# Kernel tuning notes

Measured on AMD Instinct MI355X. Metric: run time of the kernel, lower is better.

## Reference

```python
import jax, jax.numpy as jnp
from jax import lax
import numpy as np

D_MODEL = 1024
BATCH = 2
SEQ = 8192
DEPTH = 1
DEC_BATCH = 128
DEC_SEQ = 8
PAST_LEN = 2048
PAGE_SIZE = 128

D_MIX = D_MODEL
HG_HEADS = 8
HG_DK = 64
HG_DV = 64
HG_QK = HG_HEADS * HG_DK
HG_WIDTH = HG_HEADS * HG_DV
HG_CHUNK = 64
SB_HEADS = 8
SB_DH = 64
SB_WIDTH = SB_HEADS * SB_DH
SB_QBLOCK = 128
SB_SCALE = SB_DH ** -0.5
SB_BIAS_INIT = -7.0
N_MEM = 256
CA_HEADS = 4
CA_DH = D_MODEL // CA_HEADS
D_FF = 2816
CONV_W = 3
RMS_EPS = 1e-6
D_IN = 2 * HG_QK + 2 * HG_WIDTH + 3 * SB_WIDTH


def rmsnorm(x, g):
    xf = x.astype(jnp.float32)
    y = xf * lax.rsqrt(jnp.mean(xf * xf, axis=-1, keepdims=True) + RMS_EPS)
    return (y * g.astype(jnp.float32)).astype(x.dtype)


def hgrn2_recurrence(q, logf, k, v, s0, chunk):
    n, t, h, dk = q.shape
    dv = v.shape[-1]
    nc = t // chunk

    def to_chunks(a):
        return a.reshape(n, nc, chunk, h, a.shape[-1]).transpose(1, 0, 2, 3, 4)

    causal = jnp.tril(jnp.ones((chunk, chunk), dtype=bool))[None, :, :, None, None]

    def step(s, inp):
        qc, lfc, kc, vc = inp
        b = jnp.cumsum(lfc, axis=1)
        o_inter = jnp.einsum('nthk,nhkv->nthv', qc * jnp.exp(b), s)
        diff = jnp.where(causal, b[:, :, None] - b[:, None, :], 0.0)
        decay = jnp.where(causal, jnp.exp(diff), 0.0)
        att = jnp.einsum('nthk,ntshk,nshk->nhts', qc, decay, kc)
        o_intra = jnp.einsum('nhts,nshv->nthv', att, vc)
        b_last = b[:, -1]
        s_new = jnp.exp(b_last)[..., None] * s + jnp.einsum(
            'nshk,nshv->nhkv', kc * jnp.exp(b_last[:, None] - b), vc)
        return s_new, o_inter + o_intra

    s_t, o = lax.scan(step, s0, (to_chunks(q), to_chunks(logf), to_chunks(k), to_chunks(v)))
    return o.transpose(1, 0, 2, 3, 4).reshape(n, t, h, dv), s_t


def sb_attend(q, k, v, bias, q_pos, k_pos):
    z = jnp.einsum('nqhd,nkhd->nhqk', q.astype(jnp.float32), k.astype(jnp.float32)) * SB_SCALE
    z = z + bias.astype(jnp.float32)[None, :, None, None]
    strict = (k_pos[None, :] < q_pos[:, None])[None, None]
    c = jnp.where(strict, jax.nn.log_sigmoid(-z), 0.0)
    later = lax.cumsum(c, axis=3, reverse=True) - c
    a = jnp.where(strict, jnp.exp(jax.nn.log_sigmoid(z) + later), 0.0)
    return jnp.einsum('nhqk,nkhd->nqhd', a, v.astype(jnp.float32))


def stick_breaking(q, k, v, bias, q_offset):
    n, t, h, d = q.shape
    qb = min(SB_QBLOCK, t)
    nb = t // qb
    k_pos = jnp.arange(k.shape[1])

    def one_block(i):
        q_blk = lax.dynamic_slice_in_dim(q, i * qb, qb, axis=1)
        q_pos = q_offset + i * qb + jnp.arange(qb)
        return sb_attend(q_blk, k, v, bias, q_pos, k_pos)

    o = lax.map(one_block, jnp.arange(nb))
    return o.transpose(1, 0, 2, 3, 4).reshape(n, t, h, d)


def token_mix(h, p, lb, s0, past_k, past_v, chunk):
    n, t, _ = h.shape
    f32 = jnp.float32
    proj = h @ p['w_in']
    sizes = [HG_QK, HG_QK, HG_WIDTH, HG_WIDTH, SB_WIDTH, SB_WIDTH, SB_WIDTH]
    cuts = [int(c) for c in np.cumsum(sizes)[:-1]]
    hq, hf, hi, hgate, sq, sk, sv = jnp.split(proj, cuts, axis=-1)
    q = hq.reshape(n, t, HG_HEADS, HG_DK).astype(f32)
    f = lb + (1.0 - lb) * jax.nn.sigmoid(hf.reshape(n, t, HG_HEADS, HG_DK).astype(f32))
    vin = hi.reshape(n, t, HG_HEADS, HG_DV).astype(f32)
    o_hg, s_t = hgrn2_recurrence(q, jnp.log(f), 1.0 - f, vin, s0.astype(f32), chunk)
    o_hg = o_hg * lax.rsqrt(jnp.mean(o_hg * o_hg, axis=-1, keepdims=True) + RMS_EPS)
    o_hg = o_hg.reshape(n, t, HG_WIDTH) * p['hg_norm'].astype(f32) * jax.nn.silu(hgate.astype(f32))
    qs = sq.reshape(n, t, SB_HEADS, SB_DH)
    ks = sk.reshape(n, t, SB_HEADS, SB_DH)
    vs = sv.reshape(n, t, SB_HEADS, SB_DH)
    if past_k is None:
        keys, vals, offset = ks, vs, 0
    else:
        keys = jnp.concatenate([past_k.astype(ks.dtype), ks], axis=1)
        vals = jnp.concatenate([past_v.astype(vs.dtype), vs], axis=1)
        offset = past_k.shape[1]
    o_sb = stick_breaking(qs, keys, vals, p['sb_bias'], offset).reshape(n, t, SB_WIDTH)
    mixed = jnp.concatenate([o_hg, o_sb], axis=-1).astype(h.dtype) @ p['w_o']
    return mixed, s_t, ks, vs


def cross_attend(h, mk, mv, p):
    n, t, _ = h.shape
    q = (h @ p['w_cq']).reshape(n, t, CA_HEADS, CA_DH)
    s = jnp.einsum('nthd,nmhd->nhtm', q.astype(jnp.float32), mk.astype(jnp.float32)) * (CA_DH ** -0.5)
    pr = jax.nn.softmax(s, axis=-1)
    o = jnp.einsum('nhtm,nmhd->nthd', pr, mv.astype(jnp.float32))
    return o.reshape(n, t, CA_HEADS * CA_DH).astype(h.dtype) @ p['w_co']


def conv_ffn(h, p, buf):
    t = h.shape[1]
    u = h @ p['w_up']
    ext = jnp.concatenate([buf.astype(u.dtype), u], axis=1)
    c = p['conv_b'] + sum(p['conv_w'][j] * ext[:, j:j + t] for j in range(CONV_W))
    gate, val = jnp.split(c, 2, axis=-1)
    y = (jax.nn.gelu(gate, approximate=True) * val) @ p['w_down']
    return y, ext[:, t:]


def layer_forward(x, p, lb, s0, past_k, past_v, buf, mk, mv, chunk):
    mixed, s_t, k_new, v_new = token_mix(rmsnorm(x, p['g_mix_pre']), p, lb, s0, past_k, past_v, chunk)
    x = x + rmsnorm(mixed, p['g_mix_post'])
    x = x + rmsnorm(cross_attend(rmsnorm(x, p['g_ca_pre']), mk, mv, p), p['g_ca_post'])
    y, buf_new = conv_ffn(rmsnorm(x, p['g_ffn_pre']), p, buf)
    x = x + rmsnorm(y, p['g_ffn_post'])
    return x, s_t, k_new, v_new, buf_new


def memory_kv(mem, g, w_ck, w_cv):
    n = mem.shape[0]
    mn = rmsnorm(mem, g)
    mk = (mn @ w_ck).reshape(n, N_MEM, CA_HEADS, CA_DH)
    mv = (mn @ w_cv).reshape(n, N_MEM, CA_HEADS, CA_DH)
    return mk, mv


def setup_inputs(seed: int = 0) -> dict:
    key = jax.random.key(seed)
    ks = jax.random.split(key, 32)
    f32 = jnp.float32

    def nrm(k, shape, scale):
        return jax.random.normal(k, shape, f32) * scale

    def gain(k, shape):
        return 1.0 + 0.1 * jax.random.normal(k, shape, f32)

    n_pages = PAST_LEN // PAGE_SIZE
    n_pool = (DEC_BATCH * n_pages * 5) // 4
    perm = jax.random.permutation(ks[0], n_pool)
    page_table = perm[:DEC_BATCH * n_pages].reshape(DEC_BATCH, n_pages).astype(jnp.int32)
    return {
        'x_prompt': nrm(ks[1], (BATCH, SEQ, D_MODEL), 1.0),
        'x_sample': nrm(ks[2], (DEC_BATCH, DEC_SEQ, D_MODEL), 1.0),
        'cache_sb_k': nrm(ks[3], (DEPTH, n_pool, PAGE_SIZE, SB_HEADS, SB_DH), 1.0),
        'cache_sb_v': nrm(ks[4], (DEPTH, n_pool, PAGE_SIZE, SB_HEADS, SB_DH), 1.0),
        'state_hgrn': nrm(ks[5], (DEPTH, DEC_BATCH, HG_HEADS, HG_DK, HG_DV), 0.5),
        'state_ffn_conv': nrm(ks[6], (DEPTH, DEC_BATCH, CONV_W - 1, 2 * D_FF), 1.0),
        'cache_mem_k': nrm(ks[7], (DEPTH, DEC_BATCH, N_MEM, CA_HEADS, CA_DH), 1.0),
        'cache_mem_v': nrm(ks[8], (DEPTH, DEC_BATCH, N_MEM, CA_HEADS, CA_DH), 1.0),
        'page_table': page_table,
        'mem_prompt': nrm(ks[9], (BATCH, N_MEM, D_MODEL), 1.0),
        'w_in': nrm(ks[10], (DEPTH, D_MODEL, D_IN), D_MODEL ** -0.5),
        'hg_norm': gain(ks[11], (DEPTH, HG_WIDTH)),
        'hg_lb': nrm(ks[12], (DEPTH + 1, HG_QK), 0.5),
        'sb_bias': SB_BIAS_INIT + nrm(ks[29], (DEPTH, SB_HEADS), 0.5),
        'w_o': nrm(ks[13], (DEPTH, D_MIX, D_MODEL), D_MIX ** -0.5),
        'g_mix_pre': gain(ks[14], (DEPTH, D_MODEL)),
        'g_mix_post': gain(ks[15], (DEPTH, D_MODEL)),
        'g_ca_pre': gain(ks[16], (DEPTH, D_MODEL)),
        'g_ca_post': gain(ks[17], (DEPTH, D_MODEL)),
        'g_mem': gain(ks[18], (DEPTH, D_MODEL)),
        'w_cq': nrm(ks[19], (DEPTH, D_MODEL, D_MODEL), D_MODEL ** -0.5),
        'w_ck': nrm(ks[20], (DEPTH, D_MODEL, D_MODEL), D_MODEL ** -0.5),
        'w_cv': nrm(ks[21], (DEPTH, D_MODEL, D_MODEL), D_MODEL ** -0.5),
        'w_co': nrm(ks[22], (DEPTH, D_MODEL, D_MODEL), D_MODEL ** -0.5),
        'g_ffn_pre': gain(ks[23], (DEPTH, D_MODEL)),
        'g_ffn_post': gain(ks[24], (DEPTH, D_MODEL)),
        'w_up': nrm(ks[25], (DEPTH, D_MODEL, 2 * D_FF), D_MODEL ** -0.5),
        'conv_w': nrm(ks[26], (DEPTH, CONV_W, 2 * D_FF), CONV_W ** -0.5),
        'conv_b': nrm(ks[27], (DEPTH, 2 * D_FF), 0.01),
        'w_down': nrm(ks[28], (DEPTH, D_FF, D_MODEL), D_FF ** -0.5),
    }


def reference(x_prompt, x_sample, cache_sb_k, cache_sb_v, state_hgrn, state_ffn_conv,
              cache_mem_k, cache_mem_v, page_table, mem_prompt,
              w_in, hg_norm, hg_lb, sb_bias, w_o, g_mix_pre, g_mix_post, g_ca_pre, g_ca_post, g_mem,
              w_cq, w_ck, w_cv, w_co, g_ffn_pre, g_ffn_post, w_up, conv_w, conv_b, w_down):
    n_prompt, seq_len, _ = x_prompt.shape
    n_dec, dec_len, _ = x_sample.shape
    n_pages = page_table.shape[1]
    past_len = n_pages * PAGE_SIZE
    lower_bounds = jnp.cumsum(jax.nn.softmax(hg_lb.astype(jnp.float32), axis=0), axis=0)

    yp, ys = x_prompt, x_sample
    kp_l, vp_l, sp_l, bp_l, mkp_l, mvp_l = [], [], [], [], [], []
    ks_l, vs_l, ss_l, bs_l = [], [], [], []
    for l in range(DEPTH):
        p = {'w_in': w_in[l], 'hg_norm': hg_norm[l], 'sb_bias': sb_bias[l], 'w_o': w_o[l],
             'g_mix_pre': g_mix_pre[l], 'g_mix_post': g_mix_post[l],
             'g_ca_pre': g_ca_pre[l], 'g_ca_post': g_ca_post[l],
             'w_cq': w_cq[l], 'w_co': w_co[l],
             'g_ffn_pre': g_ffn_pre[l], 'g_ffn_post': g_ffn_post[l],
             'w_up': w_up[l], 'conv_w': conv_w[l], 'conv_b': conv_b[l], 'w_down': w_down[l]}
        lb = lower_bounds[l].reshape(HG_HEADS, HG_DK)

        mk_p, mv_p = memory_kv(mem_prompt, g_mem[l], w_ck[l], w_cv[l])
        s0_p = jnp.zeros((n_prompt, HG_HEADS, HG_DK, HG_DV), jnp.float32)
        buf_p = jnp.zeros((n_prompt, CONV_W - 1, 2 * D_FF), x_prompt.dtype)
        yp, s_p, k_p, v_p, nb_p = layer_forward(yp, p, lb, s0_p, None, None, buf_p,
                                                mk_p, mv_p, min(HG_CHUNK, seq_len))

        past_k = cache_sb_k[l][page_table].reshape(n_dec, past_len, SB_HEADS, SB_DH)
        past_v = cache_sb_v[l][page_table].reshape(n_dec, past_len, SB_HEADS, SB_DH)
        ys, s_s, k_s, v_s, nb_s = layer_forward(ys, p, lb, state_hgrn[l], past_k, past_v,
                                                state_ffn_conv[l], cache_mem_k[l], cache_mem_v[l],
                                                dec_len)

        kp_l.append(k_p); vp_l.append(v_p); sp_l.append(s_p); bp_l.append(nb_p)
        mkp_l.append(mk_p); mvp_l.append(mv_p)
        ks_l.append(k_s); vs_l.append(v_s); ss_l.append(s_s); bs_l.append(nb_s)

    return (yp, ys,
            jnp.stack(kp_l), jnp.stack(vp_l), jnp.stack(sp_l), jnp.stack(bp_l),
            jnp.stack(mkp_l), jnp.stack(mvp_l),
            jnp.stack(ks_l), jnp.stack(vs_l), jnp.stack(ss_l), jnp.stack(bs_l))
```

## Files before the change

kernel.hip:

```cpp
#include <hip/hip_runtime.h>
#include <cstdio>
#include <cstdint>
namespace pg8 {
#define PG8_LAS __attribute__((address_space(3)))
typedef unsigned short bf16_t;
typedef short bf16x8 __attribute__((ext_vector_type(8)));
typedef float f32x4 __attribute__((ext_vector_type(4)));
typedef unsigned u32x4 __attribute__((ext_vector_type(4)));
constexpr int BM = 256, BK = 64, HALF = 128, HTB = HALF * BK * 2  , STAGE_BYTES = 8 * HTB, NXCD = 8, WGM = 8;

__host__ __device__ __forceinline__ int lds_byte(int r, int c) { const int st = (r >> 4) * 2 + (c >> 5), rr = r & 15, cc = c & 31, ob = rr * 64 + cc * 2; return st * 1024 + (ob ^ (((ob >> 9) & 1) << 5)); }
__host__ __device__ __forceinline__ void stage_rc(int b, int& R, int& C) { const int st = b / 1024, sb = b % 1024, swz = sb ^ (((sb >> 9) & 1) << 5); R = (st >> 1) * 16 + swz / 64; C = (st & 1) * 32 + (swz % 64) / 2; }
__host__ __device__ __forceinline__ int perm32(int rho) { const int n = rho >> 4, i = rho & 15; return 8 * (i >> 2) + 4 * n + (i & 3); }

struct Unit { int pm, pn; };
struct Gemm { const bf16_t* A; const bf16_t* Bt; int M, N, K; };

struct StaticOrder {
    int nM, nN, nwg, G, c;
    __host__ __device__ void init(int M, int N, int G_, int c_) { nM = M / BM; nN = N / BM; nwg = nM * nN; G = G_; c = c_; }
    __host__ __device__ bool next(int i, Unit& u) const {
        const long L = (long)i * G + c; if (L >= nwg) return false;
        int wgid = (int)L; { const int q = nwg / NXCD, r = nwg % NXCD, xcd = wgid % NXCD, off = wgid / NXCD; wgid = (xcd < r ? xcd * (q + 1) : r * (q + 1) + (xcd - r) * q) + off; }
        const int nig = WGM * nN, gid = wgid / nig, fm = gid * WGM, gsz = (nM - fm) < WGM ? (nM - fm) : WGM;
// ... 75 lines not shown
                for (int bj = 0; bj < 2; ++bj) {
                    const int col = col0 + bj * HALF;
                    const f32x4 v0 = acc[ai][bj][m][0], v1 = acc[ai][bj][m][1];
                    *(u32x4*)(dst + (size_t)row * 512 + col) = pk8(v0 * sc, v1 * sc);
                    if (fp) { float* f = row < 16384 ? fp + (size_t)row * 512 + col : fs + (size_t)(row - 16384) * 512 + col; *(f32x4*)f = v0; *(f32x4*)(f + 4) = v1; }
                }
            }
    }
};

struct EpiMemKV {
    static constexpr bool PERM = true, AFTER_DRAIN = false;
    bf16_t *MK, *MV; float *ok, *ov;
    __device__ __forceinline__ void operator()(const f32x4 (&acc)[2][2][4][2], const Unit& u, int wr, int wc, int fr, int fq) const {
        const int seg = u.pn >> 2;
        const int row0 = u.pm * BM + wr * 64 + fr, col0 = (u.pn & 3) * BM + wc * 32 + 8 * fq;
        bf16_t* dst = seg == 0 ? MK : MV; float* fo = seg == 0 ? ok : ov;
#pragma unroll
        for (int ai = 0; ai < 2; ++ai)
#pragma unroll
            for (int m = 0; m < 4; ++m) {
                const int row = row0 + ai * HALF + m * 16;
#pragma unroll
                for (int bj = 0; bj < 2; ++bj) {
                    const int col = col0 + bj * HALF;
                    const f32x4 v0 = acc[ai][bj][m][0], v1 = acc[ai][bj][m][1];
                    *(u32x4*)(dst + (size_t)row * 1024 + col) = pk8(v0, v1);
                    *(f32x4*)(fo + (size_t)row * 1024 + col) = v0; *(f32x4*)(fo + (size_t)row * 1024 + col + 4) = v1;
                }
            }
    }
};

template <class Epi, class Sched, bool ALIGN_EPI = false, bool SP2 = false>
__device__ __forceinline__ void gemm_phase(PG8_LAS unsigned char* lds, const Gemm g, const Sched& S, const Epi& E) {
    const int tid = threadIdx.x, wid = __builtin_amdgcn_readfirstlane(tid >> 6), lane = tid & 63, wr = wid >> 2, wc = wid & 3, fr = lane & 15, fq = lane >> 4;
    const int K = g.K, nt = K / BK;
    unsigned voffA[2], voffB[2];
#pragma unroll
    for (int i = 0; i < 2; ++i) { int R, C; stage_rc(tid * 16 + i * 8192, R, C); const int Rb = Epi::PERM ? ((R & ~31) + perm32(R & 31)) : R;
        voffA[i] = (unsigned)(R * K + C) * 2u; voffB[i] = (unsigned)(Rb * K + C) * 2u; }
    const size_t kstep = (size_t)(BK * 2);
    const size_t hstep = (size_t)HALF * K * 2;
    const size_t tstep = 2 * hstep;
    const unsigned ldsw = (unsigned)wid * 1024u;
    const int aoff = lds_byte(wr * 64 + fr, fq * 8), boff = lds_byte(wc * 32 + fr, fq * 8);
#define PG8_SA(b, h) (((b) * 2 + (h)) * HTB)
#define PG8_SB(b, h) ((4 + (b) * 2 + (h)) * HTB)
#define PG8_STAGE(bufoff, gbase, voff) do { _Pragma("unroll") for (int _i = 0; _i < 2; ++_i) \
        __builtin_amdgcn_global_load_lds((const unsigned*)((const char*)(gbase) + (voff)[_i]), (PG8_LAS unsigned*)(lds + (bufoff) + ldsw + _i * 8192), 16, 0, 0); } while (0)
#define PG8_LDA(dst, b, h) do { _Pragma("unroll") for (int m = 0; m < 4; ++m) _Pragma("unroll") for (int k = 0; k < 2; ++k) dst[m][k] = *(const PG8_LAS bf16x8*)(lds + PG8_SA(b, h) + aoff + m * 2048 + k * 1024); } while (0)
#define PG8_LDB(dst, b, h) do { _Pragma("unroll") for (int n = 0; n < 2; ++n) _Pragma("unroll") for (int k = 0; k < 2; ++k) dst[n][k] = *(const PG8_LAS bf16x8*)(lds + PG8_SB(b, h) + boff + n * 2048 + k * 1024); } while (0)
#define PG8_MMA(ai, bj, At, Bt) do { __builtin_amdgcn_s_setprio(1); _Pragma("unroll") for (int m = 0; m < 4; ++m) _Pragma("unroll") for (int n = 0; n < 2; ++n) _Pragma("unroll") for (int k = 0; k < 2; ++k) \
        acc[ai][bj][m][n] = __builtin_amdgcn_mfma_f32_16x16x32_bf16(Bt[n][k], At[m][k], acc[ai][bj][m][n], 0, 0, 0); __builtin_amdgcn_s_setprio(0); } while (0)
#define PG8_WAIT_V(n) asm volatile("s_waitcnt vmcnt(" #n ")" ::: "memory")
#define PG8_WAIT_L(n) asm volatile("s_waitcnt lgkmcnt(" #n ")" ::: "memory")
#define PG8_BAR __builtin_amdgcn_s_barrier()
#define PG8_SCHED __builtin_amdgcn_sched_barrier(0)
    Unit cur, nxt; int ui = 0;
    if (!S.next(0, cur)) return;
    f32x4 acc[2][2][4][2];
#pragma unroll
    for (int a = 0; a < 2; ++a)
#pragma unroll
        for (int b = 0; b < 2; ++b)
#pragma unroll
// ... 142 lines not shown
            const unsigned og = xb_add(&bar[XB_TOP], 1u);
            const unsigned tg = og / nx;
            if (og + 1u == (tg + 1u) * nx) xb_add(&bar[XB_TOPGEN], 1u);
            else XB_SPIN(xb_ld(&bar[XB_TOPGEN]) == tg, bar);
            __builtin_amdgcn_fence(__ATOMIC_ACQUIRE, "agent");
            xb_add(&bar[XB_XGEN(b.x)], 1u);
            asm volatile("s_waitcnt vmcnt(0)" ::: "memory");
        } else {
            XB_SPIN(xb_ld(&bar[XB_XGEN(b.x)]) == gen, bar);
            __builtin_amdgcn_fence(__ATOMIC_ACQUIRE, "agent");
            asm volatile("s_waitcnt vmcnt(0)" ::: "memory");
        }
    }
    __syncthreads();
}
#define PROBE_PH -1
constexpr int NWAVES = 8, NTHREADS = 512;
constexpr int DM = 1024, SEQ = 8192, NBATCH = 2, MP = NBATCH * SEQ, NDEC = 128, TDEC = 8, MS = NDEC * TDEC, MT = MP + MS;
constexpr int DIN = 3584, HW = 512, NH = 8, HD = 64;
constexpr int NMEM = 256, CAH = 4, CAD = 256, DFF = 2816, DFF2 = 5632;
constexpr int PAST = 2048, PAGE = 128, NPAGES = 16;
constexpr float RMS_EPS = 1e-6f, LOG2E = 1.4426950408889634f;
constexpr float SQ_SCALE = 0.125f * LOG2E;
constexpr float CQ_SCALE = 0.0625f * LOG2E;
enum { I_XP = 0, I_XS, I_CK, I_CV, I_SH, I_SC, I_MK, I_MV, I_PT, I_MEM, I_WIN, I_HGN, I_HLB, I_SBB, I_WO, I_GMIXPRE, I_GMIXPOST, I_GCAPRE, I_GCAPOST, I_GMEM,
       I_WCQ, I_WCK, I_WCV, I_WCO, I_GFFNPRE, I_GFFNPOST, I_WUP, I_CONVW, I_CONVB, I_WDN, N_IN };
constexpr size_t O_YP = 0, O_YS = 16777216, O_KP = 17825792, O_VP = 26214400, O_HP = 34603008, O_CP = 34668544, O_MKP = 34691072, O_MVP = 35215360,
                 O_KS = 35739648, O_VS = 36263936, O_HS = 36788224, O_CS = 40982528, O_END = 42424320;
constexpr size_t MiB = 1u << 20;
constexpr size_t WS_CTL = 0, CTL_ZERO_BYTES = 1 * MiB;
constexpr size_t WS_WIN = 2 * MiB, WS_WO = 9 * MiB, WS_WCQ = 11 * MiB, WS_WCO = 13 * MiB, WS_WCKV = 15 * MiB, WS_WUP = 19 * MiB, WS_WDN = 30 * MiB;
constexpr size_t WS_LB = 36 * MiB, WS_MN = 37 * MiB, WS_MK = 38 * MiB, WS_MV = 39 * MiB;
constexpr size_t WS_H = 40 * MiB, WS_QH = 74 * MiB, WS_LF = 91 * MiB, WS_VH = 125 * MiB, WS_GH = 142 * MiB, WS_SQ = 159 * MiB, WS_SK = 176 * MiB, WS_SV = 193 * MiB;
constexpr size_t WS_OMIX = 210 * MiB, WS_BR = 244 * MiB, WS_X1 = 278 * MiB, WS_X2 = 346 * MiB, WS_QCA = 414 * MiB, WS_U = 448 * MiB, WS_G = 635 * MiB, WS_UCT = 730 * MiB, WS_DC = 762 * MiB, WS_SCT = 763 * MiB, WS_SBP = 780 * MiB, WS_END = 786 * MiB;
constexpr int CW_BAR = 4096;
constexpr int RING_OFF = 0, RING_BYTES = 162816, LDSCTL_OFF = RING_BYTES, MISC_OFF = LDSCTL_OFF + 320, LDS_BYTES = 163840;

typedef unsigned short bf16;
typedef unsigned v4u __attribute__((ext_vector_type(4)));
typedef unsigned v2u __attribute__((ext_vector_type(2)));
typedef float f32x4 __attribute__((ext_vector_type(4)));
using pg8::pk_bf16;
__device__ __forceinline__ float bf2f(unsigned short b) { return __uint_as_float((unsigned)b << 16); }
__device__ __forceinline__ float bflo(unsigned w) { return __uint_as_float(w << 16); }
__device__ __forceinline__ float bfhi(unsigned w) { return __uint_as_float(w & 0xffff0000u); }
__device__ __forceinline__ unsigned short f2bf(float f) { return (unsigned short)(pk_bf16(f, 0.f) & 0xffffu); }
__device__ __forceinline__ float wave_sum(float v) {
#pragma unroll
    for (int o = 1; o < 64; o <<= 1) v += __shfl_xor(v, o);
    return v;
}
__device__ __forceinline__ float rdlane(float v, int l) { return __uint_as_float((unsigned)__builtin_amdgcn_readlane((int)__float_as_uint(v), l)); }

struct Args { const void* in[N_IN]; float* out; unsigned char* ws; int ph_lo, ph_hi; };
struct Ctx { const void* const* in; float* out; unsigned char* ws; LAS unsigned char* lds; int tid, lane, wave, gw, ngw; };

__device__ __forceinline__ void p0_transpose_item(const float* W, int K, int N, bf16* WT, int row_off, LAS float* scr, int item, int lane) {
    const int nblk = N / 32, kb = item / nblk, nb = item % nblk, k0 = 64 * kb, n0 = 32 * nb;
#pragma unroll 8
    for (int i = 0; i < 32; ++i) { const int kk = 2 * i + (lane >> 5); scr[kk * 33 + (lane & 31)] = W[(size_t)(k0 + kk) * N + n0 + (lane & 31)]; }
    LDS_WAIT(); asm volatile("" ::: "memory");
    const int c = lane & 7;
#pragma unroll
    for (int j = 0; j < 4; ++j) { const int n = (lane >> 3) + 8 * j; const LAS float* s = scr + (8 * c) * 33 + n;
        v4u o; o.x = pk_bf16(s[0 * 33], s[1 * 33]); o.y = pk_bf16(s[2 * 33], s[3 * 33]); o.z = pk_bf16(s[4 * 33], s[5 * 33]); o.w = pk_bf16(s[6 * 33], s[7 * 33]);
        *(v4u*)(WT + (size_t)(row_off + n0 + n) * K + k0 + 8 * c) = o; }
    LDS_WAIT(); asm volatile("" ::: "memory");
}
__device__ __forceinline__ void rms_row_to_bf16(const float* xrow, const float* g, bf16* orow, int lane) {
    const f32x4* xr = (const f32x4*)xrow + lane; const f32x4* gr = (const f32x4*)g + lane;
    f32x4 v[4]; float s = 0.f;
#pragma unroll
    for (int j = 0; j < 4; ++j) { v[j] = xr[64 * j]; s += (v[j].x * v[j].x + v[j].y * v[j].y) + (v[j].z * v[j].z + v[j].w * v[j].w); }
    const float r = rsqrtf(wave_sum(s) * (1.f / DM) + RMS_EPS);
    v2u* o8 = (v2u*)orow + lane;
#pragma unroll
    for (int j = 0; j < 4; ++j) { const f32x4 gg = gr[64 * j]; v2u w; w.x = pk_bf16(v[j].x * r * gg.x, v[j].y * r * gg.y); w.y = pk_bf16(v[j].z * r * gg.z, v[j].w * r * gg.w); o8[64 * j] = w; }
}
__device__ __forceinline__ void p0_prologue(const Ctx& C) {
    LAS float* scr = (LAS float*)(C.lds + RING_OFF + C.wave * 16384);
    const float* w_in = (const float*)C.in[I_WIN]; const float* w_o = (const float*)C.in[I_WO]; const float* w_cq = (const float*)C.in[I_WCQ]; const float* w_ck = (const float*)C.in[I_WCK];
    const float* w_cv = (const float*)C.in[I_WCV]; const float* w_co = (const float*)C.in[I_WCO]; const float* w_up = (const float*)C.in[I_WUP]; const float* w_dn = (const float*)C.in[I_WDN];
    bf16* Win = (bf16*)(C.ws + WS_WIN); bf16* Wo = (bf16*)(C.ws + WS_WO); bf16* Wcq = (bf16*)(C.ws + WS_WCQ); bf16* Wco = (bf16*)(C.ws + WS_WCO); bf16* Wckv = (bf16*)(C.ws + WS_WCKV);
    bf16* Wup = (bf16*)(C.ws + WS_WUP); bf16* Wdn = (bf16*)(C.ws + WS_WDN);
    constexpr int I_IN = (DM / 64) * (DIN / 32), I_SQ = (DM / 64) * (DM / 32), I_UP = (DM / 64) * (DFF2 / 32), I_DN = (DFF / 64) * (DM / 32);
    constexpr int NITEMS = I_IN + 5 * I_SQ + I_UP + I_DN;
    for (int it = C.gw; it < NITEMS; it += C.ngw) {
        int r = it;
        if (r < I_IN) { p0_transpose_item(w_in, DM, DIN, Win, 0, scr, r, C.lane); continue; } r -= I_IN;
        if (r < I_SQ) { p0_transpose_item(w_o, DM, DM, Wo, 0, scr, r, C.lane); continue; } r -= I_SQ;
        if (r < I_SQ) { p0_transpose_item(w_cq, DM, DM, Wcq, 0, scr, r, C.lane); continue; } r -= I_SQ;
        if (r < I_SQ) { p0_transpose_item(w_co, DM, DM, Wco, 0, scr, r, C.lane); continue; } r -= I_SQ;
        if (r < I_SQ) { p0_transpose_item(w_ck, DM, DM, Wckv, 0, scr, r, C.lane); continue; } r -= I_SQ;
        if (r < I_SQ) { p0_transpose_item(w_cv, DM, DM, Wckv, DM, scr, r, C.lane); continue; } r -= I_SQ;
        if (r < I_UP) { p0_transpose_item(w_up, DM, DFF2, Wup, 0, scr, r, C.lane); continue; } r -= I_UP;
        p0_transpose_item(w_dn, DFF, DM, Wdn, 0, scr, r, C.lane);
    }
    const float* xp = (const float*)C.in[I_XP]; const float* xs = (const float*)C.in[I_XS]; const float* mem = (const float*)C.in[I_MEM];
    bf16* H = (bf16*)(C.ws + WS_H); bf16* MN = (bf16*)(C.ws + WS_MN);
    const float* g_pre = (const float*)C.in[I_GMIXPRE]; const float* g_mem = (const float*)C.in[I_GMEM];
    for (int m = C.gw; m < MT + NBATCH * NMEM; m += C.ngw) {
        if (m < MP) rms_row_to_bf16(xp + (size_t)m * DM, g_pre, H + (size_t)m * DM, C.lane);
        else if (m < MT) rms_row_to_bf16(xs + (size_t)(m - MP) * DM, g_pre, H + (size_t)m * DM, C.lane);
        else rms_row_to_bf16(mem + (size_t)(m - MT) * DM, g_mem, MN + (size_t)(m - MT) * DM, C.lane);
    }
    if (C.gw == 0) {
        const float* lbp = (const float*)C.in[I_HLB]; float* LB = (float*)(C.ws + WS_LB);
        for (int k = C.lane; k < HW; k += 64) { const float a = lbp[k], b = lbp[HW + k]; LB[k] = 1.f / (1.f + __expf(b - a)); }
    }
}
typedef short bf16x8s __attribute__((ext_vector_type(8)));
typedef short s16x4 __attribute__((ext_vector_type(4)));
typedef short v4i16_t __attribute__((ext_vector_type(4)));
constexpr int HRS = 72;
__device__ __forceinline__ s16x4 tr4(const LAS bf16* p) { return __builtin_bit_cast(s16x4, __builtin_amdgcn_ds_read_tr16_b64_v4i16((LAS v4i16_t*)p)); }
__device__ __forceinline__ bf16x8s cat8(s16x4 lo, s16x4 hi) { return (bf16x8s){lo[0], lo[1], lo[2], lo[3], hi[0], hi[1], hi[2], hi[3]}; }
__device__ __forceinline__ f32x4 mfma16(bf16x8s a, bf16x8s b, f32x4 c) { return __builtin_amdgcn_mfma_f32_16x16x32_bf16(a, b, c, 0, 0, 0); }
__device__ __forceinline__ void hg_stage_v(const bf16* VH, int r0, int h, LAS bf16* Vt, int lane) {
#pragma unroll
    for (int it = 0; it < 8; ++it) { const int row = it * 8 + (lane >> 3), ch = lane & 7; const v4u w = *(const v4u*)(VH + (size_t)(r0 + row) * HW + h * HD + ch * 8); *(LAS v4u*)(Vt + row * HRS + ch * 8) = w; }
}
__device__ __forceinline__ void hgrn_h1(const Ctx& C, int cid) {
    const float* LF = (const float*)(C.ws + WS_LF); const bf16* VH = (const bf16*)(C.ws + WS_VH);
    float* UCT = (float*)(C.ws + WS_UCT); float* DC = (float*)(C.ws + WS_DC);
    const int lane = C.lane, i = lane & 15, g = lane >> 4;
    const int chain = cid >> 7, ci = cid & 127, b = chain >> 3, h = chain & 7, r0 = b * SEQ + ci * 64;
    LAS bf16* Vt = (LAS bf16*)(C.lds + RING_OFF + C.wave * 18432); LAS bf16* Kt = Vt + 64 * HRS;
    hg_stage_v(VH, r0, h, Vt, lane);
// ... 584 lines not shown
        else { xin = X2 + (size_t)m * DM; xout = m < MP ? C.out + O_YP + (size_t)m * DM : C.out + O_YS + (size_t)(m - MP) * DM; }
        thin_row(xin, BR + (size_t)m * DM, gpost, xout, gpre, WHICH == 2 ? nullptr : H + (size_t)m * DM, C.lane);
    }
}

__device__ __forceinline__ void p6_naive(const Ctx& C) {
    const bf16* QCA = (const bf16*)(C.ws + WS_QCA); const bf16* MK = (const bf16*)(C.ws + WS_MK); const bf16* MV = (const bf16*)(C.ws + WS_MV);
    const float* cmk = (const float*)C.in[I_MK]; const float* cmv = (const float*)C.in[I_MV]; bf16* OCA = (bf16*)(C.ws + WS_OMIX);
    const int lane = C.lane;
    for (int it = C.gw; it < MT * CAH; it += C.ngw) {
        const int row = it >> 2, h = it & 3;
        const v2u qw = *((const v2u*)(QCA + (size_t)row * DM + h * CAD) + lane);
        const float q0 = bflo(qw.x), q1 = bfhi(qw.x), q2 = bflo(qw.y), q3 = bfhi(qw.y);
        float mx = -1e30f, l = 0.f, o0 = 0.f, o1 = 0.f, o2 = 0.f, o3 = 0.f;
        for (int m = 0; m < NMEM; ++m) {
            float k0, k1, k2, k3, v0, v1, v2, v3;
            if (row < MP) { const size_t off = ((size_t)((row >> 13) * NMEM + m)) * DM + h * CAD; const v2u kw = *((const v2u*)(MK + off) + lane), vw = *((const v2u*)(MV + off) + lane);
                k0 = bflo(kw.x); k1 = bfhi(kw.x); k2 = bflo(kw.y); k3 = bfhi(kw.y); v0 = bflo(vw.x); v1 = bfhi(vw.x); v2 = bflo(vw.y); v3 = bfhi(vw.y); }
            else { const size_t off = ((size_t)(((row - MP) >> 3) * NMEM + m)) * DM + h * CAD; const f32x4 kw = *((const f32x4*)(cmk + off) + lane), vw = *((const f32x4*)(cmv + off) + lane);
                k0 = kw.x; k1 = kw.y; k2 = kw.z; k3 = kw.w; v0 = vw.x; v1 = vw.y; v2 = vw.z; v3 = vw.w; }
            const float s = wave_sum(q0 * k0 + q1 * k1 + q2 * k2 + q3 * k3);
            const float mn = fmaxf(mx, s), sc = exp2f(mx - mn), p = exp2f(s - mn);
            l = l * sc + p; o0 = o0 * sc + p * v0; o1 = o1 * sc + p * v1; o2 = o2 * sc + p * v2; o3 = o3 * sc + p * v3; mx = mn;
        }
        const float il = 1.f / l; v2u w; w.x = pk_bf16(o0 * il, o1 * il); w.y = pk_bf16(o2 * il, o3 * il);
        *((v2u*)(OCA + (size_t)row * DM + h * CAD) + lane) = w;
    }
}

__device__ __forceinline__ float gelu_tanh(float x) { return x / (1.f + __expf(-1.5957691216057308f * (x + 0.044715f * x * x * x))); }
__device__ __forceinline__ void ld8(const bf16* p, float (&v)[8]) { const v4u w = *(const v4u*)p; v[0] = bflo(w.x); v[1] = bfhi(w.x); v[2] = bflo(w.y); v[3] = bfhi(w.y); v[4] = bflo(w.z); v[5] = bfhi(w.z); v[6] = bflo(w.w); v[7] = bfhi(w.w); }
__device__ __forceinline__ void ld8f(const float* p, float (&v)[8]) { const f32x4 a = *(const f32x4*)p, b = *(const f32x4*)(p + 4); v[0] = a.x; v[1] = a.y; v[2] = a.z; v[3] = a.w; v[4] = b.x; v[5] = b.y; v[6] = b.z; v[7] = b.w; }
__device__ __forceinline__ void p10_convgate(const Ctx& C) {
    const bf16* U = (const bf16*)(C.ws + WS_U); bf16* G = (bf16*)(C.ws + WS_G);
    const float* cw = (const float*)C.in[I_CONVW]; const float* cb = (const float*)C.in[I_CONVB]; const float* sc = (const float*)C.in[I_SC];
    constexpr int NCH = DFF / 8, NPI = (MP / 32) * NCH, NSI = NDEC * NCH;
    const int gt = C.gw * 64 + C.lane, ngt = C.ngw * 64;
    for (int it = gt; it < NPI + NSI; it += ngt) {
        int row0, nrows, c; float m1[2][8], m2[2][8];
        if (it < NPI) { const int seg = it / NCH; c = (it % NCH) * 8; row0 = seg * 32; nrows = 32;
            if ((row0 & (SEQ - 1)) == 0) {
#pragma unroll
                for (int hf = 0; hf < 2; ++hf)
#pragma unroll
                    for (int e = 0; e < 8; ++e) { m1[hf][e] = 0.f; m2[hf][e] = 0.f; }
            } else {
#pragma unroll
                for (int hf = 0; hf < 2; ++hf) { ld8(U + (size_t)(row0 - 1) * DFF2 + c + hf * DFF, m1[hf]); ld8(U + (size_t)(row0 - 2) * DFF2 + c + hf * DFF, m2[hf]); }
            }
        } else { const int j = it - NPI, n = j / NCH; c = (j % NCH) * 8; row0 = MP + n * TDEC; nrows = TDEC;
#pragma unroll
            for (int hf = 0; hf < 2; ++hf) { ld8f(sc + ((size_t)n * 2 + 1) * DFF2 + c + hf * DFF, m1[hf]); ld8f(sc + ((size_t)n * 2) * DFF2 + c + hf * DFF, m2[hf]); }
        }
        float w0[2][8], w1[2][8], w2[2][8], bb[2][8];
#pragma unroll
        for (int hf = 0; hf < 2; ++hf) { ld8f(cw + c + hf * DFF, w0[hf]); ld8f(cw + DFF2 + c + hf * DFF, w1[hf]); ld8f(cw + 2 * DFF2 + c + hf * DFF, w2[hf]); ld8f(cb + c + hf * DFF, bb[hf]); }
        const bf16* up = U + (size_t)row0 * DFF2 + c; bf16* gp = G + (size_t)row0 * DFF + c;
#pragma unroll 4
        for (int r = 0; r < nrows; ++r) {
            float u[2][8], res[2][8];
            ld8(up + (size_t)r * DFF2, u[0]); ld8(up + (size_t)r * DFF2 + DFF, u[1]);
#pragma unroll
            for (int hf = 0; hf < 2; ++hf)
#pragma unroll
                for (int e = 0; e < 8; ++e) { res[hf][e] = bb[hf][e] + w0[hf][e] * m2[hf][e] + w1[hf][e] * m1[hf][e] + w2[hf][e] * u[hf][e]; m2[hf][e] = m1[hf][e]; m1[hf][e] = u[hf][e]; }
            v4u o;
            o.x = pk_bf16(gelu_tanh(res[0][0]) * res[1][0], gelu_tanh(res[0][1]) * res[1][1]); o.y = pk_bf16(gelu_tanh(res[0][2]) * res[1][2], gelu_tanh(res[0][3]) * res[1][3]);
            o.z = pk_bf16(gelu_tanh(res[0][4]) * res[1][4], gelu_tanh(res[0][5]) * res[1][5]); o.w = pk_bf16(gelu_tanh(res[0][6]) * res[1][6], gelu_tanh(res[0][7]) * res[1][7]);
            *(v4u*)(gp + (size_t)r * DFF) = o;
        }
    }
}
enum { PH_PRO = 0, PH_INPROJ, PH_MIX1, PH_SCAN, PH_MIX3, PH_OPROJ, PH_THIN0, PH_CQ, PH_CA, PH_CO, PH_THIN1, PH_UP, PH_CONV, PH_DOWN, PH_THIN2, NPH };
#ifndef MK_ONE_LAUNCH
#define MK_ONE_LAUNCH 1
#endif
__global__ void __launch_bounds__(NTHREADS, 2) fwd(Args args) {
    extern __shared__ __attribute__((aligned(16))) unsigned char lds_raw[];
    Ctx C;
    C.in = args.in; C.out = args.out; C.ws = args.ws; C.lds = (LAS unsigned char*)lds_raw;
    C.tid = threadIdx.x; C.lane = C.tid & 63; C.wave = __builtin_amdgcn_readfirstlane(C.tid >> 6);
    C.gw = blockIdx.x * NWAVES + C.wave; C.ngw = gridDim.x * NWAVES;
    const int G = gridDim.x, bid = blockIdx.x;
    volatile LAS unsigned* MISC = (volatile LAS unsigned*)(C.lds + MISC_OFF);
    for (int u = C.tid; u < (LDS_BYTES - LDSCTL_OFF) / 4; u += NTHREADS) ((LAS unsigned*)(C.lds + LDSCTL_OFF))[u] = 0u;
    __syncthreads();
    const int lo = args.ph_lo, hi = args.ph_hi;
    XcdBarrier bar; bar.bar = (unsigned*)(C.ws + WS_CTL) + CW_BAR; bar.x = 0; bar.st = nullptr;
    bar = xcd_barrier_post((unsigned*)(C.ws + WS_CTL) + CW_BAR, MISC + 8);
#define IN(k) (lo <= (k) && (k) < hi)
#define SEAM(k) do { if (IN(k) && IN((k) + 1)) xcd_barrier(bar); } while (0)
#define PHASE(k, ...) do { if (IN(k)) { __VA_ARGS__ if constexpr (PROBE_PH == (k)) { __VA_ARGS__ } } } while (0)
    bf16* H = (bf16*)(C.ws + WS_H);
    PHASE(PH_PRO, p0_prologue(C);); SEAM(PH_PRO);
    PHASE(PH_INPROJ, { pg8::Gemm g{H, (const bf16*)(C.ws + WS_WIN), MT, DIN, DM}; pg8::StaticOrder S; S.init(MT, DIN, G, bid);
          pg8::EpiInProj E{(bf16*)(C.ws + WS_QH), (bf16*)(C.ws + WS_VH), (bf16*)(C.ws + WS_GH), (bf16*)(C.ws + WS_SQ), (bf16*)(C.ws + WS_SK), (bf16*)(C.ws + WS_SV), (float*)(C.ws + WS_LF),
                           (const float*)(C.ws + WS_LB), C.out + O_KP, C.out + O_VP, C.out + O_KS, C.out + O_VS, SQ_SCALE};
          pg8::gemm_phase<pg8::EpiInProj, pg8::StaticOrder, true, true>(C.lds + RING_OFF, g, S, E); }
        { pg8::Gemm g{(const bf16*)(C.ws + WS_MN), (const bf16*)(C.ws + WS_WCKV), NBATCH * NMEM, 2 * DM, DM}; pg8::StaticOrder S; S.init(NBATCH * NMEM, 2 * DM, G, (bid + G - 184 % G) % G);
          pg8::EpiMemKV E{(bf16*)(C.ws + WS_MK), (bf16*)(C.ws + WS_MV), C.out + O_MKP, C.out + O_MVP};
          pg8::gemm_phase<pg8::EpiMemKV, pg8::StaticOrder, true, true>(C.lds + RING_OFF, g, S, E); }); SEAM(PH_INPROJ);
    PHASE(PH_MIX1, p2_mix1(C);); SEAM(PH_MIX1);
    PHASE(PH_SCAN, hgrn_h2(C); sbs_combine(C);); SEAM(PH_SCAN);
    PHASE(PH_MIX3, p4_mix3(C);); SEAM(PH_MIX3);
    PHASE(PH_OPROJ, pg8::Gemm g{(const bf16*)(C.ws + WS_OMIX), (const bf16*)(C.ws + WS_WO), MT, DM, DM}; pg8::StaticOrder S; S.init(MT, DM, G, bid);
        pg8::EpiStore<false> E{(bf16*)(C.ws + WS_BR), DM, 1.f, nullptr};
        pg8::gemm_phase<pg8::EpiStore<false>, pg8::StaticOrder, true, true>(C.lds + RING_OFF, g, S, E);); SEAM(PH_OPROJ);
    PHASE(PH_THIN0, p_thin<0>(C);); SEAM(PH_THIN0);
    PHASE(PH_CQ, pg8::Gemm g{H, (const bf16*)(C.ws + WS_WCQ), MT, DM, DM}; pg8::StaticOrder S; S.init(MT, DM, G, bid);
        pg8::EpiStore<false> E{(bf16*)(C.ws + WS_QCA), DM, CQ_SCALE, nullptr};
        pg8::gemm_phase<pg8::EpiStore<false>, pg8::StaticOrder, true, true>(C.lds + RING_OFF, g, S, E);); SEAM(PH_CQ);
    PHASE(PH_CA, ca_phase(C);); SEAM(PH_CA);
    PHASE(PH_CO, pg8::Gemm g{(const bf16*)(C.ws + WS_OMIX), (const bf16*)(C.ws + WS_WCO), MT, DM, DM}; pg8::StaticOrder S; S.init(MT, DM, G, bid);
        pg8::EpiStore<false> E{(bf16*)(C.ws + WS_BR), DM, 1.f, nullptr};
        pg8::gemm_phase<pg8::EpiStore<false>, pg8::StaticOrder, true, true>(C.lds + RING_OFF, g, S, E);); SEAM(PH_CO);
    PHASE(PH_THIN1, p_thin<1>(C);); SEAM(PH_THIN1);
    PHASE(PH_UP, pg8::Gemm g{H, (const bf16*)(C.ws + WS_WUP), MT, DFF2, DM}; pg8::StaticOrder S; S.init(MT, DFF2, G, bid);
        pg8::EpiStore<true> E{(bf16*)(C.ws + WS_U), DFF2, 1.f, C.out};
        pg8::gemm_phase<pg8::EpiStore<true>, pg8::StaticOrder, true, true>(C.lds + RING_OFF, g, S, E);); SEAM(PH_UP);
    PHASE(PH_CONV, p10_convgate(C);); SEAM(PH_CONV);
    PHASE(PH_DOWN, pg8::Gemm g{(const bf16*)(C.ws + WS_G), (const bf16*)(C.ws + WS_WDN), MT, DM, DFF}; pg8::StaticOrder S; S.init(MT, DM, G, bid);
        pg8::EpiStore<false> E{(bf16*)(C.ws + WS_BR), DM, 1.f, nullptr};
        pg8::gemm_phase<pg8::EpiStore<false>, pg8::StaticOrder, true, true>(C.lds + RING_OFF, g, S, E);); SEAM(PH_DOWN);
    PHASE(PH_THIN2, p_thin<2>(C););
#undef IN
#undef PHASE
#undef SEAM
}

extern "C" void kernel_launch(void* const* d_in, const int* in_sizes, int n_in, void* d_out, int out_size, void* d_ws, size_t ws_size, hipStream_t stream) {
    static int grid = 0;
    if (grid == 0) {
        if (n_in != N_IN || (size_t)out_size != O_END || ws_size < WS_END) { fprintf(stderr, "kernel_launch: unexpected problem: n_in %d out %d ws %zu\n", n_in, out_size, ws_size); grid = -1; return; }
        int dev = 0, cus = 0, per_cu = 0;
        if (hipGetDevice(&dev) != hipSuccess || hipDeviceGetAttribute(&cus, hipDeviceAttributeMultiprocessorCount, dev) != hipSuccess) { grid = -1; return; }
        if (hipFuncSetAttribute((const void*)fwd, hipFuncAttributeMaxDynamicSharedMemorySize, LDS_BYTES) != hipSuccess) { fprintf(stderr, "kernel_launch: hipFuncSetAttribute failed\n"); grid = -1; return; }
        if (hipOccupancyMaxActiveBlocksPerMultiprocessor(&per_cu, (const void*)fwd, NTHREADS, LDS_BYTES) != hipSuccess || per_cu < 1) fprintf(stderr, "kernel_launch: occupancy query says %d\n", per_cu);
        (void)hipGetLastError();
        grid = cus;
    }
    if (grid < 0) return;
    (void)hipMemsetAsync((char*)d_ws + WS_CTL, 0, CTL_ZERO_BYTES, stream);
    Args a{};
    for (int i = 0; i < N_IN; ++i) a.in[i] = d_in[i];
    a.out = (float*)d_out; a.ws = (unsigned char*)d_ws;
    a.ph_lo = 0; a.ph_hi = NPH;
    hipLaunchKernelGGL(fwd, dim3(grid), dim3(NTHREADS), LDS_BYTES, stream, a);
}
```

Measured before the change: 1.501 ms.

## Fuse causal depthwise conv and GELU gate into up-projection GEMM epilogue

Permutes the up-projection weight columns so each 256-wide output tile holds matching gate and value halves. The causal width-3 conv and GELU gating then run in the GEMM epilogue using DPP lane shifts and an LDS halo, writing G directly. Only tile-boundary rows are fixed afterwards from saved fp32 partials, and decode rows keep a separate path. This removes the full round trip of the large U intermediate through memory for prompt rows, at the cost of extra epilogue barriers, LDS use and more complex boundary handling.

```diff
diff --git a/kernel.hip b/kernel.hip
--- a/kernel.hip
+++ b/kernel.hip
@@ -131,6 +131,89 @@
     }
 };
 
+
+__device__ __forceinline__ float dpp_ror(float x, int n) { return n == 1 ? __uint_as_float((unsigned)__builtin_amdgcn_update_dpp(0, (int)__float_as_uint(x), 0x121, 0xf, 0xf, true)) : __uint_as_float((unsigned)__builtin_amdgcn_update_dpp(0, (int)__float_as_uint(x), 0x122, 0xf, 0xf, true)); }
+__device__ __forceinline__ float dpp_shr1(float old, float x) { return __uint_as_float((unsigned)__builtin_amdgcn_update_dpp((int)__float_as_uint(old), (int)__float_as_uint(x), 0x111, 0xf, 0xf, false)); }
+__device__ __forceinline__ float dpp_shr2(float old, float x) { return __uint_as_float((unsigned)__builtin_amdgcn_update_dpp((int)__float_as_uint(old), (int)__float_as_uint(x), 0x112, 0xf, 0xf, false)); }
+__device__ __forceinline__ float gelu_t(float x) { return x / (1.f + __expf(-1.5957691216057308f * (x + 0.044715f * x * x * x))); }
+struct EpiUpConv {
+    static constexpr bool PERM = true, AFTER_DRAIN = false;
+    bf16_t* G; bf16_t* U; float* outb; float* FIX; float* ULAST; const float* cw; const float* cb; PG8_LAS float* XB;
+    __device__ __forceinline__ void operator()(const f32x4 (&acc)[2][2][4][2], const Unit& u, int wr, int wc, int fr, int fq) const {
+        const int gc0 = u.pn * 128 + wc * 32 + 8 * fq;
+        if (u.pm >= 64) {
+            const int row0 = u.pm * BM + wr * 64 + fr, colp = u.pn * BM + wc * 32 + 8 * fq;
+#pragma unroll
+            for (int ai = 0; ai < 2; ++ai)
+#pragma unroll
+                for (int m = 0; m < 4; ++m) {
+                    const int row = row0 + ai * HALF + m * 16, r2 = row - 16384, t = r2 & 7;
+                    float* cap = t >= 6 ? outb + 40982528 + (size_t)((r2 >> 3) * 2 + (t - 6)) * 5632 + gc0 : nullptr;
+#pragma unroll
+                    for (int bj = 0; bj < 2; ++bj) {
+                        const f32x4 v0 = acc[ai][bj][m][0], v1 = acc[ai][bj][m][1];
+                        *(u32x4*)(U + (size_t)row * 5632 + colp + bj * HALF) = pk8(v0, v1);
+                        if (cap) { *(f32x4*)(cap + bj * 2816) = v0; *(f32x4*)(cap + bj * 2816 + 4) = v1; }
+                    }
+                }
+            return;
+        }
+        if (fr >= 14) {
+#pragma unroll
+            for (int ai = 0; ai < 2; ++ai)
+#pragma unroll
+                for (int bj = 0; bj < 2; ++bj)
+#pragma unroll
+                    for (int n = 0; n < 2; ++n) {
+                        const f32x4 v = acc[ai][bj][3][n];
+                        *(PG8_LAS f32x4*)(XB + ((2 * ai + wr) * 2 + (fr - 14)) * 256 + bj * HALF + wc * 32 + 8 * fq + 4 * n) = v;
+                        if (ai == 1 && wr == 1) {
+                            *(f32x4*)(ULAST + (size_t)(u.pm * 2 + fr - 14) * 5632 + bj * 2816 + gc0 + 4 * n) = v;
+                            if ((u.pm & 31) == 31) *(f32x4*)(outb + 34668544 + (size_t)((u.pm >> 5) * 2 + fr - 14) * 5632 + bj * 2816 + gc0 + 4 * n) = v;
+                        }
+                    }
+        }
+        asm volatile("s_waitcnt lgkmcnt(0)" ::: "memory"); __builtin_amdgcn_s_barrier(); asm volatile("" ::: "memory");
+#pragma unroll
+        for (int ai = 0; ai < 2; ++ai) {
+            const int chunk = 2 * ai + wr;
+#pragma unroll
+            for (int n = 0; n < 2; ++n) {
+                const int gc = gc0 + 4 * n;
+                f32x4 w0[2], w1[2], w2[2], bb[2], h1[2], h2[2];
+#pragma unroll
+                for (int bj = 0; bj < 2; ++bj) {
+                    w0[bj] = *(const f32x4*)(cw + bj * 2816 + gc); w1[bj] = *(const f32x4*)(cw + 5632 + bj * 2816 + gc); w2[bj] = *(const f32x4*)(cw + 2 * 5632 + bj * 2816 + gc); bb[bj] = *(const f32x4*)(cb + bj * 2816 + gc);
+                    if (chunk > 0) { h1[bj] = *(const PG8_LAS f32x4*)(XB + ((chunk - 1) * 2 + 1) * 256 + bj * HALF + wc * 32 + 8 * fq + 4 * n); h2[bj] = *(const PG8_LAS f32x4*)(XB + ((chunk - 1) * 2) * 256 + bj * HALF + wc * 32 + 8 * fq + 4 * n); }
+                    else { h1[bj] = (f32x4){0.f, 0.f, 0.f, 0.f}; h2[bj] = (f32x4){0.f, 0.f, 0.f, 0.f}; }
+                }
+#pragma unroll
+                for (int m = 0; m < 4; ++m) {
+                    f32x4 c[2];
+#pragma unroll
+                    for (int bj = 0; bj < 2; ++bj)
+#pragma unroll
+                        for (int e = 0; e < 4; ++e) {
+                            const float cur = acc[ai][bj][m][n][e];
+                            const float o1 = m ? dpp_ror(acc[ai][bj][m ? m - 1 : 0][n][e], 1) : h1[bj][e];
+                            const float o2 = m ? dpp_ror(acc[ai][bj][m ? m - 1 : 0][n][e], 2) : (fr == 0 ? h2[bj][e] : h1[bj][e]);
+                            const float p1 = dpp_shr1(o1, cur), p2 = dpp_shr2(o2, cur);
+                            c[bj][e] = bb[bj][e] + w0[bj][e] * p2 + w1[bj][e] * p1 + w2[bj][e] * cur;
+                        }
+                    const int row = u.pm * BM + ai * HALF + wr * 64 + m * 16 + fr;
+                    if (chunk == 0 && m == 0 && fr < 2) {
+                        *(f32x4*)(FIX + (size_t)(u.pm * 2 + fr) * 5632 + gc) = c[0]; *(f32x4*)(FIX + (size_t)(u.pm * 2 + fr) * 5632 + 2816 + gc) = c[1];
+                    } else {
+                        typedef unsigned u32x2 __attribute__((ext_vector_type(2)));
+                        const u32x2 ow = {pk_bf16(gelu_t(c[0][0]) * c[1][0], gelu_t(c[0][1]) * c[1][1]), pk_bf16(gelu_t(c[0][2]) * c[1][2], gelu_t(c[0][3]) * c[1][3])};
+                        *(u32x2*)(G + (size_t)row * 2816 + gc) = ow;
+                    }
+                }
+            }
+        }
+        asm volatile("s_waitcnt lgkmcnt(0)" ::: "memory"); __builtin_amdgcn_s_barrier(); asm volatile("" ::: "memory");
+    }
+};
 template <class Epi, class Sched, bool ALIGN_EPI = false, bool SP2 = false>
 __device__ __forceinline__ void gemm_phase(PG8_LAS unsigned char* lds, const Gemm g, const Sched& S, const Epi& E) {
     const int tid = threadIdx.x, wid = __builtin_amdgcn_readfirstlane(tid >> 6), lane = tid & 63, wr = wid >> 2, wc = wid & 3, fr = lane & 15, fq = lane >> 4;
@@ -339,8 +422,9 @@
 constexpr size_t WS_WIN = 2 * MiB, WS_WO = 9 * MiB, WS_WCQ = 11 * MiB, WS_WCO = 13 * MiB, WS_WCKV = 15 * MiB, WS_WUP = 19 * MiB, WS_WDN = 30 * MiB;
 constexpr size_t WS_LB = 36 * MiB, WS_MN = 37 * MiB, WS_MK = 38 * MiB, WS_MV = 39 * MiB;
 constexpr size_t WS_H = 40 * MiB, WS_QH = 74 * MiB, WS_LF = 91 * MiB, WS_VH = 125 * MiB, WS_GH = 142 * MiB, WS_SQ = 159 * MiB, WS_SK = 176 * MiB, WS_SV = 193 * MiB;
-constexpr size_t WS_OMIX = 210 * MiB, WS_BR = 244 * MiB, WS_X1 = 278 * MiB, WS_X2 = 346 * MiB, WS_QCA = 414 * MiB, WS_U = 448 * MiB, WS_G = 635 * MiB, WS_UCT = 730 * MiB, WS_DC = 762 * MiB, WS_SCT = 763 * MiB, WS_SBP = 780 * MiB, WS_END = 786 * MiB;
+constexpr size_t WS_OMIX = 210 * MiB, WS_BR = 244 * MiB, WS_X1 = 278 * MiB, WS_X2 = 346 * MiB, WS_QCA = 414 * MiB, WS_U = 448 * MiB, WS_G = 635 * MiB, WS_UCT = 730 * MiB, WS_DC = 762 * MiB, WS_SCT = 763 * MiB, WS_SBP = 780 * MiB, WS_FIX = 786 * MiB, WS_ULAST = 790 * MiB, WS_END = 794 * MiB;
 constexpr int CW_BAR = 4096;
+constexpr int XB_OFF = 131072;
 constexpr int RING_OFF = 0, RING_BYTES = 162816, LDSCTL_OFF = RING_BYTES, MISC_OFF = LDSCTL_OFF + 320, LDS_BYTES = 163840;
 
 typedef unsigned short bf16;
@@ -362,8 +446,10 @@
 struct Args { const void* in[N_IN]; float* out; unsigned char* ws; int ph_lo, ph_hi; };
 struct Ctx { const void* const* in; float* out; unsigned char* ws; LAS unsigned char* lds; int tid, lane, wave, gw, ngw; };
 
+template <bool UPPERM = false>
 __device__ __forceinline__ void p0_transpose_item(const float* W, int K, int N, bf16* WT, int row_off, LAS float* scr, int item, int lane) {
     const int nblk = N / 32, kb = item / nblk, nb = item % nblk, k0 = 64 * kb, n0 = 32 * nb;
+    const int r0 = UPPERM ? (n0 < DFF ? 256 * (n0 >> 7) + (n0 & 127) : 256 * ((n0 - DFF) >> 7) + 128 + ((n0 - DFF) & 127)) : n0;
 #pragma unroll 8
     for (int i = 0; i < 32; ++i) { const int kk = 2 * i + (lane >> 5); scr[kk * 33 + (lane & 31)] = W[(size_t)(k0 + kk) * N + n0 + (lane & 31)]; }
     LDS_WAIT(); asm volatile("" ::: "memory");
@@ -371,7 +457,7 @@
 #pragma unroll
     for (int j = 0; j < 4; ++j) { const int n = (lane >> 3) + 8 * j; const LAS float* s = scr + (8 * c) * 33 + n;
         v4u o; o.x = pk_bf16(s[0 * 33], s[1 * 33]); o.y = pk_bf16(s[2 * 33], s[3 * 33]); o.z = pk_bf16(s[4 * 33], s[5 * 33]); o.w = pk_bf16(s[6 * 33], s[7 * 33]);
-        *(v4u*)(WT + (size_t)(row_off + n0 + n) * K + k0 + 8 * c) = o; }
+        *(v4u*)(WT + (size_t)(row_off + r0 + n) * K + k0 + 8 * c) = o; }
     LDS_WAIT(); asm volatile("" ::: "memory");
 }
 __device__ __forceinline__ void rms_row_to_bf16(const float* xrow, const float* g, bf16* orow, int lane) {
@@ -400,7 +486,7 @@
         if (r < I_SQ) { p0_transpose_item(w_co, DM, DM, Wco, 0, scr, r, C.lane); continue; } r -= I_SQ;
         if (r < I_SQ) { p0_transpose_item(w_ck, DM, DM, Wckv, 0, scr, r, C.lane); continue; } r -= I_SQ;
         if (r < I_SQ) { p0_transpose_item(w_cv, DM, DM, Wckv, DM, scr, r, C.lane); continue; } r -= I_SQ;
-        if (r < I_UP) { p0_transpose_item(w_up, DM, DFF2, Wup, 0, scr, r, C.lane); continue; } r -= I_UP;
+        if (r < I_UP) { p0_transpose_item<true>(w_up, DM, DFF2, Wup, 0, scr, r, C.lane); continue; } r -= I_UP;
         p0_transpose_item(w_dn, DFF, DM, Wdn, 0, scr, r, C.lane);
     }
     const float* xp = (const float*)C.in[I_XP]; const float* xs = (const float*)C.in[I_XS]; const float* mem = (const float*)C.in[I_MEM];
@@ -1051,42 +1137,51 @@
 __device__ __forceinline__ void ld8(const bf16* p, float (&v)[8]) { const v4u w = *(const v4u*)p; v[0] = bflo(w.x); v[1] = bfhi(w.x); v[2] = bflo(w.y); v[3] = bfhi(w.y); v[4] = bflo(w.z); v[5] = bfhi(w.z); v[6] = bflo(w.w); v[7] = bfhi(w.w); }
 __device__ __forceinline__ void ld8f(const float* p, float (&v)[8]) { const f32x4 a = *(const f32x4*)p, b = *(const f32x4*)(p + 4); v[0] = a.x; v[1] = a.y; v[2] = a.z; v[3] = a.w; v[4] = b.x; v[5] = b.y; v[6] = b.z; v[7] = b.w; }
 __device__ __forceinline__ void p10_convgate(const Ctx& C) {
-    const bf16* U = (const bf16*)(C.ws + WS_U); bf16* G = (bf16*)(C.ws + WS_G);
+    const bf16* U = (const bf16*)(C.ws + WS_U); bf16* G = (bf16*)(C.ws + WS_G); const float* FIX = (const float*)(C.ws + WS_FIX); const float* UL = (const float*)(C.ws + WS_ULAST);
     const float* cw = (const float*)C.in[I_CONVW]; const float* cb = (const float*)C.in[I_CONVB]; const float* sc = (const float*)C.in[I_SC];
-    constexpr int NCH = DFF / 8, NPI = (MP / 32) * NCH, NSI = NDEC * NCH;
+    constexpr int NCH = DFF / 8, NSI = NDEC * NCH, NFX = (MP / 256) * 2 * NCH;
     const int gt = C.gw * 64 + C.lane, ngt = C.ngw * 64;
-    for (int it = gt; it < NPI + NSI; it += ngt) {
-        int row0, nrows, c; float m1[2][8], m2[2][8];
-        if (it < NPI) { const int seg = it / NCH; c = (it % NCH) * 8; row0 = seg * 32; nrows = 32;
-            if ((row0 & (SEQ - 1)) == 0) {
+    for (int it = gt; it < NSI + NFX; it += ngt) {
+        if (it < NSI) {
+            const int n = it / NCH, c = (it % NCH) * 8, row0 = MP + n * TDEC, cp = 256 * (c >> 7) + (c & 127);
+            float m1[2][8], m2[2][8], w0[2][8], w1[2][8], w2[2][8], bb[2][8];
+#pragma unroll
+            for (int hf = 0; hf < 2; ++hf) { ld8f(sc + ((size_t)n * 2 + 1) * DFF2 + c + hf * DFF, m1[hf]); ld8f(sc + ((size_t)n * 2) * DFF2 + c + hf * DFF, m2[hf]);
+                ld8f(cw + c + hf * DFF, w0[hf]); ld8f(cw + DFF2 + c + hf * DFF, w1[hf]); ld8f(cw + 2 * DFF2 + c + hf * DFF, w2[hf]); ld8f(cb + c + hf * DFF, bb[hf]); }
+#pragma unroll
+            for (int r = 0; r < TDEC; ++r) {
+                float u[2][8], res[2][8];
+                ld8(U + (size_t)(row0 + r) * DFF2 + cp, u[0]); ld8(U + (size_t)(row0 + r) * DFF2 + cp + 128, u[1]);
 #pragma unroll
                 for (int hf = 0; hf < 2; ++hf)
 #pragma unroll
-                    for (int e = 0; e < 8; ++e) { m1[hf][e] = 0.f; m2[hf][e] = 0.f; }
-            } else {
-#pragma unroll
-                for (int hf = 0; hf < 2; ++hf) { ld8(U + (size_t)(row0 - 1) * DFF2 + c + hf * DFF, m1[hf]); ld8(U + (size_t)(row0 - 2) * DFF2 + c + hf * DFF, m2[hf]); }
+                    for (int e = 0; e < 8; ++e) { res[hf][e] = bb[hf][e] + w0[hf][e] * m2[hf][e] + w1[hf][e] * m1[hf][e] + w2[hf][e] * u[hf][e]; m2[hf][e] = m1[hf][e]; m1[hf][e] = u[hf][e]; }
+                v4u o;
+                o.x = pk_bf16(gelu_tanh(res[0][0]) * res[1][0], gelu_tanh(res[0][1]) * res[1][1]); o.y = pk_bf16(gelu_tanh(res[0][2]) * res[1][2], gelu_tanh(res[0][3]) * res[1][3]);
+                o.z = pk_bf16(gelu_tanh(res[0][4]) * res[1][4], gelu_tanh(res[0][5]) * res[1][5]); o.w = pk_bf16(gelu_tanh(res[0][6]) * res[1][6], gelu_tanh(res[0][7]) * res[1][7]);
+                *(v4u*)(G + (size_t)(row0 + r) * DFF + c) = o;
             }
-        } else { const int j = it - NPI, n = j / NCH; c = (j % NCH) * 8; row0 = MP + n * TDEC; nrows = TDEC;
-#pragma unroll
-            for (int hf = 0; hf < 2; ++hf) { ld8f(sc + ((size_t)n * 2 + 1) * DFF2 + c + hf * DFF, m1[hf]); ld8f(sc + ((size_t)n * 2) * DFF2 + c + hf * DFF, m2[hf]); }
-        }
-        float w0[2][8], w1[2][8], w2[2][8], bb[2][8];
-#pragma unroll
-        for (int hf = 0; hf < 2; ++hf) { ld8f(cw + c + hf * DFF, w0[hf]); ld8f(cw + DFF2 + c + hf * DFF, w1[hf]); ld8f(cw + 2 * DFF2 + c + hf * DFF, w2[hf]); ld8f(cb + c + hf * DFF, bb[hf]); }
-        const bf16* up = U + (size_t)row0 * DFF2 + c; bf16* gp = G + (size_t)row0 * DFF + c;
-#pragma unroll 4
-        for (int r = 0; r < nrows; ++r) {
-            float u[2][8], res[2][8];
-            ld8(up + (size_t)r * DFF2, u[0]); ld8(up + (size_t)r * DFF2 + DFF, u[1]);
-#pragma unroll
-            for (int hf = 0; hf < 2; ++hf)
-#pragma unroll
-                for (int e = 0; e < 8; ++e) { res[hf][e] = bb[hf][e] + w0[hf][e] * m2[hf][e] + w1[hf][e] * m1[hf][e] + w2[hf][e] * u[hf][e]; m2[hf][e] = m1[hf][e]; m1[hf][e] = u[hf][e]; }
+        } else {
+            const int j = it - NSI, pr = j / NCH, c = (j % NCH) * 8, pm = pr >> 1, rr = pr & 1;
+            float res[2][8];
+#pragma unroll
+            for (int hf = 0; hf < 2; ++hf) {
+                ld8f(FIX + (size_t)pr * DFF2 + c + hf * DFF, res[hf]);
+                if (pm & 31) {
+                    float a1[8], w0[8]; ld8f(UL + (size_t)((pm - 1) * 2 + 1) * DFF2 + c + hf * DFF, a1); ld8f(cw + c + hf * DFF, w0);
+                    if (rr == 0) { float a2[8], w1[8]; ld8f(UL + (size_t)((pm - 1) * 2) * DFF2 + c + hf * DFF, a2); ld8f(cw + DFF2 + c + hf * DFF, w1);
+#pragma unroll
+                        for (int e = 0; e < 8; ++e) res[hf][e] += w0[e] * a2[e] + w1[e] * a1[e];
+                    } else {
+#pragma unroll
+                        for (int e = 0; e < 8; ++e) res[hf][e] += w0[e] * a1[e];
+                    }
+                }
+            }
             v4u o;
             o.x = pk_bf16(gelu_tanh(res[0][0]) * res[1][0], gelu_tanh(res[0][1]) * res[1][1]); o.y = pk_bf16(gelu_tanh(res[0][2]) * res[1][2], gelu_tanh(res[0][3]) * res[1][3]);
             o.z = pk_bf16(gelu_tanh(res[0][4]) * res[1][4], gelu_tanh(res[0][5]) * res[1][5]); o.w = pk_bf16(gelu_tanh(res[0][6]) * res[1][6], gelu_tanh(res[0][7]) * res[1][7]);
-            *(v4u*)(gp + (size_t)r * DFF) = o;
+            *(v4u*)(G + (size_t)(pm * 256 + rr) * DFF + c) = o;
         }
     }
 }
@@ -1135,8 +1230,8 @@
         pg8::gemm_phase<pg8::EpiStore<false>, pg8::StaticOrder, true, true>(C.lds + RING_OFF, g, S, E);); SEAM(PH_CO);
     PHASE(PH_THIN1, p_thin<1>(C);); SEAM(PH_THIN1);
     PHASE(PH_UP, pg8::Gemm g{H, (const bf16*)(C.ws + WS_WUP), MT, DFF2, DM}; pg8::StaticOrder S; S.init(MT, DFF2, G, bid);
-        pg8::EpiStore<true> E{(bf16*)(C.ws + WS_U), DFF2, 1.f, C.out};
-        pg8::gemm_phase<pg8::EpiStore<true>, pg8::StaticOrder, true, true>(C.lds + RING_OFF, g, S, E);); SEAM(PH_UP);
+        pg8::EpiUpConv E{(bf16*)(C.ws + WS_G), (bf16*)(C.ws + WS_U), C.out, (float*)(C.ws + WS_FIX), (float*)(C.ws + WS_ULAST), (const float*)C.in[I_CONVW], (const float*)C.in[I_CONVB], (LAS float*)(C.lds + XB_OFF)};
+        pg8::gemm_phase<pg8::EpiUpConv, pg8::StaticOrder, true, true>(C.lds + RING_OFF, g, S, E);); SEAM(PH_UP);
     PHASE(PH_CONV, p10_convgate(C);); SEAM(PH_CONV);
     PHASE(PH_DOWN, pg8::Gemm g{(const bf16*)(C.ws + WS_G), (const bf16*)(C.ws + WS_WDN), MT, DM, DFF}; pg8::StaticOrder S; S.init(MT, DM, G, bid);
         pg8::EpiStore<false> E{(bf16*)(C.ws + WS_BR), DM, 1.f, nullptr};
```

Measured after the change: 1.432 ms. -4.6%, faster.
